# Performance work log

Measured on AMD Instinct MI355X. Metric: run time of the kernel, lower is better.

The kernel has to match this reference:

```python
"""One layer of a bidirectional hybrid encoder with parallel head groups, applied to two request groups that share one set of weights.

Per layer (pre-RMSNorm residual stream):
  h = RMSNorm(x); z = h @ w_in, whose columns are split into
    [Fourier group 256 | attention q 768 | k 256 | v 256]
  Fourier mixer  : Re(2-D orthonormal DFT over (positions, 64 channels)) in each of 4 channel groups, then a per-group linear map
  Attention mixer: GQA with 6 query heads and 2 kv heads (head_dim 128), per-head RMS QK-norm, 2-D axial rotary over the token grid,
                   bidirectional softmax over all positions, evaluated in 128-query blocks
  x += concat(fourier_out, attn_out) @ w_out
  x += CrossAttn(RMSNorm(x), RMSNorm(mem))     (4 heads, head_dim 256, QK-norm)
  x += relu(RMSNorm(x) @ w_up)^2 @ w_down
Inputs : x_prompt (BATCH, SEQ, D_MODEL), x_sample (DEC_BATCH, DEC_SEQ, D_MODEL),
         mem_prompt (BATCH, 256, D_MODEL), mem_sample (DEC_BATCH, 256, D_MODEL), weights stacked over DEPTH.
Outputs: (y_prompt (BATCH, SEQ, D_MODEL), y_sample (DEC_BATCH, DEC_SEQ, D_MODEL)).
"""
import jax, jax.numpy as jnp
from jax import lax
import numpy as np

D_MODEL = 1024
BATCH = 1
SEQ = 16384
DEPTH = 1
DEC_BATCH = 16
DEC_SEQ = 2048

GRID_W = 64
N_MEM = 256
F_GROUPS = 4
F_CH = 64
F_WIDTH = F_GROUPS * F_CH
HEAD_DIM = 128
N_Q_HEADS = 6
N_KV_HEADS = 2
Q_PER_KV = N_Q_HEADS // N_KV_HEADS
Q_WIDTH = N_Q_HEADS * HEAD_DIM
KV_WIDTH = N_KV_HEADS * HEAD_DIM
MIX_WIDTH = F_WIDTH + Q_WIDTH
IN_WIDTH = F_WIDTH + Q_WIDTH + 2 * KV_WIDTH
Q_BLOCK = 128
ROPE_AXIS_DIM = HEAD_DIM // 2
ROPE_THETA = 10000.0
X_HEADS = 4
X_HEAD_DIM = D_MODEL // X_HEADS
D_FF = 4 * D_MODEL
EPS = 1e-6


def rms_norm(x, g):
    xf = x.astype(jnp.float32)
    y = xf * lax.rsqrt(jnp.mean(xf * xf, axis=-1, keepdims=True) + EPS)
    return (y * g.astype(jnp.float32)).astype(x.dtype)


def axial_angles(n_tok):
    rows = n_tok // GRID_W
    r = jnp.repeat(jnp.arange(rows, dtype=jnp.float32), GRID_W)
    c = jnp.tile(jnp.arange(GRID_W, dtype=jnp.float32), rows)
    inv_freq = 1.0 / (ROPE_THETA ** (jnp.arange(0, ROPE_AXIS_DIM, 2, dtype=jnp.float32) / ROPE_AXIS_DIM))
    ang_r = r[:, None] * inv_freq[None, :]
    ang_c = c[:, None] * inv_freq[None, :]
    return (jnp.cos(ang_r)[:, None, :], jnp.sin(ang_r)[:, None, :],
            jnp.cos(ang_c)[:, None, :], jnp.sin(ang_c)[:, None, :])


def rotate(xp, cos, sin):
    half = xp.shape[-1] // 2
    a, b = xp[..., :half], xp[..., half:]
    return jnp.concatenate([a * cos - b * sin, b * cos + a * sin], axis=-1)


def axial_rope(x, angles):
    cr, sr, cc, sc = angles
    xf = x.astype(jnp.float32)
    out = jnp.concatenate([rotate(xf[..., :ROPE_AXIS_DIM], cr, sr),
                           rotate(xf[..., ROPE_AXIS_DIM:], cc, sc)], axis=-1)
    return out.astype(x.dtype)


def fourier_mixer(zf, w_f):
    b, s, _ = zf.shape
    zg = zf.reshape(b, s, F_GROUPS, F_CH).astype(jnp.float32)
    fr = jnp.fft.fft2(zg, axes=(1, 3), norm="ortho").real.astype(zf.dtype)
    out = jnp.einsum('bsgc,gcd->bsgd', fr, w_f)
    return out.reshape(b, s, F_WIDTH)


def block_gqa(q, k, v):
    b, s, _, d = q.shape
    nb = s // Q_BLOCK
    scale = 1.0 / np.sqrt(d).astype(np.float32)
    qb = q.reshape(b, nb, Q_BLOCK, N_KV_HEADS, Q_PER_KV, d).transpose(1, 0, 2, 3, 4, 5)
    kf = k.astype(jnp.float32)

    def one_block(qblk):
        sc = jnp.einsum('bqkgd,bskd->bkgqs', qblk.astype(jnp.float32), kf) * scale
        p = jax.nn.softmax(sc, axis=-1).astype(v.dtype)
        return jnp.einsum('bkgqs,bskd->bqkgd', p, v)

    ob = lax.map(one_block, qb)
    return ob.transpose(1, 0, 2, 3, 4, 5).reshape(b, s, N_Q_HEADS * d)


def memory_cross_attention(h, mem_n, w_cq, w_ckv, g_cq, g_ck, w_co):
    b, s, _ = h.shape
    m = mem_n.shape[1]
    q = rms_norm((h @ w_cq).reshape(b, s, X_HEADS, X_HEAD_DIM), g_cq)
    kv = mem_n @ w_ckv
    k = rms_norm(kv[..., :D_MODEL].reshape(b, m, X_HEADS, X_HEAD_DIM), g_ck)
    v = kv[..., D_MODEL:].reshape(b, m, X_HEADS, X_HEAD_DIM)
    scale = 1.0 / np.sqrt(X_HEAD_DIM).astype(np.float32)
    sc = jnp.einsum('bqhd,bmhd->bhqm', q.astype(jnp.float32), k.astype(jnp.float32)) * scale
    p = jax.nn.softmax(sc, axis=-1).astype(v.dtype)
    o = jnp.einsum('bhqm,bmhd->bqhd', p, v).reshape(b, s, D_MODEL)
    return o @ w_co


def encoder_layer(x, mem, angles, g_mix, w_in, w_fourier, g_q, g_k, w_out,
                  g_cross, g_mem, w_cq, w_ckv, g_cq, g_ck, w_co, g_mlp, w_up, w_down):
    b, s, _ = x.shape
    h = rms_norm(x, g_mix)
    z = h @ w_in
    zf = z[..., :F_WIDTH]
    zq = z[..., F_WIDTH:F_WIDTH + Q_WIDTH]
    zk = z[..., F_WIDTH + Q_WIDTH:F_WIDTH + Q_WIDTH + KV_WIDTH]
    zv = z[..., F_WIDTH + Q_WIDTH + KV_WIDTH:]
    f_out = fourier_mixer(zf, w_fourier)
    q = axial_rope(rms_norm(zq.reshape(b, s, N_Q_HEADS, HEAD_DIM), g_q), angles)
    k = axial_rope(rms_norm(zk.reshape(b, s, N_KV_HEADS, HEAD_DIM), g_k), angles)
    v = zv.reshape(b, s, N_KV_HEADS, HEAD_DIM)
    a_out = block_gqa(q, k, v)
    x = x + jnp.concatenate([f_out, a_out], axis=-1) @ w_out
    x = x + memory_cross_attention(rms_norm(x, g_cross), rms_norm(mem, g_mem),
                                   w_cq, w_ckv, g_cq, g_ck, w_co)
    u = jax.nn.relu(rms_norm(x, g_mlp) @ w_up)
    x = x + (u * u) @ w_down
    return x


def setup_inputs(seed: int = 0) -> dict:
    key = jax.random.key(seed)
    ks = jax.random.split(key, 24)
    f32 = jnp.float32

    def w(k, shape, fan_in, mult=1.0):
        return jax.random.normal(k, shape, f32) * (mult * fan_in ** -0.5)

    def gain(k, shape):
        return 1.0 + 0.02 * jax.random.normal(k, shape, f32)

    L = DEPTH
    return {
        "x_prompt": jax.random.normal(ks[0], (BATCH, SEQ, D_MODEL), f32),
        "x_sample": jax.random.normal(ks[1], (DEC_BATCH, DEC_SEQ, D_MODEL), f32),
        "mem_prompt": jax.random.normal(ks[2], (BATCH, N_MEM, D_MODEL), f32),
        "mem_sample": jax.random.normal(ks[3], (DEC_BATCH, N_MEM, D_MODEL), f32),
        "g_mix": gain(ks[4], (L, D_MODEL)),
        "w_in": w(ks[5], (L, D_MODEL, IN_WIDTH), D_MODEL),
        "w_fourier": w(ks[6], (L, F_GROUPS, F_CH, F_CH), F_CH),
        "g_q": gain(ks[7], (L, HEAD_DIM)),
        "g_k": gain(ks[8], (L, HEAD_DIM)),
        "w_out": w(ks[9], (L, MIX_WIDTH, D_MODEL), MIX_WIDTH, 0.5),
        "g_cross": gain(ks[10], (L, D_MODEL)),
        "g_mem": gain(ks[11], (L, D_MODEL)),
        "w_cq": w(ks[12], (L, D_MODEL, D_MODEL), D_MODEL),
        "w_ckv": w(ks[13], (L, D_MODEL, 2 * D_MODEL), D_MODEL),
        "g_cq": gain(ks[14], (L, X_HEAD_DIM)),
        "g_ck": gain(ks[15], (L, X_HEAD_DIM)),
        "w_co": w(ks[16], (L, D_MODEL, D_MODEL), D_MODEL, 0.5),
        "g_mlp": gain(ks[17], (L, D_MODEL)),
        "w_up": w(ks[18], (L, D_MODEL, D_FF), D_MODEL),
        "w_down": w(ks[19], (L, D_FF, D_MODEL), D_FF, 0.5),
    }


def reference(x_prompt, x_sample, mem_prompt, mem_sample, g_mix, w_in, w_fourier, g_q, g_k, w_out,
              g_cross, g_mem, w_cq, w_ckv, g_cq, g_ck, w_co, g_mlp, w_up, w_down):
    ang_p = axial_angles(x_prompt.shape[1])
    ang_s = axial_angles(x_sample.shape[1])
    yp = x_prompt
    ys = x_sample
    for l in range(DEPTH):
        p = (g_mix[l], w_in[l], w_fourier[l], g_q[l], g_k[l], w_out[l], g_cross[l], g_mem[l],
             w_cq[l], w_ckv[l], g_cq[l], g_ck[l], w_co[l], g_mlp[l], w_up[l], w_down[l])
        yp = encoder_layer(yp, mem_prompt, ang_p, *p)
        ys = encoder_layer(ys, mem_sample, ang_s, *p)
    return (yp, ys)
```

## Files before the change

### kernel.hip

```cpp
#include <hip/hip_runtime.h>
#include <hip/hip_cooperative_groups.h>
#include <cstdio>
#include <cstdint>
namespace cg = cooperative_groups;

#define LAS __attribute__((address_space(3)))
typedef unsigned short bf16_t;
typedef short bf16x8 __attribute__((ext_vector_type(8)));
typedef short s16x4 __attribute__((ext_vector_type(4)));
typedef float f32x4 __attribute__((ext_vector_type(4)));
typedef float f32x16 __attribute__((ext_vector_type(16)));
typedef unsigned u32x4 __attribute__((ext_vector_type(4)));

constexpr int DM = 1024, TP = 16384, TS = 32768, TT = TP + TS, SS_LEN = 2048, NMEMROWS = 17 * 256;
constexpr int NIN = 1792;
constexpr float EPS = 1e-6f;
constexpr size_t MiB = 1u << 20, KiB = 1024;
constexpr size_t WS_SS2 = 0, WS_SS3 = 196608;
constexpr size_t WS_ROPE = 512 * KiB;
constexpr size_t WS_F1P = 640 * KiB, WS_F2P = 768 * KiB, WS_F1S = 832 * KiB, WS_F2S = 840 * KiB;
constexpr size_t WS_WIN = 1 * MiB, WS_WOUT = WS_WIN + 3584 * KiB, WS_WCQ = WS_WOUT + 2 * MiB, WS_WCKV = WS_WCQ + 2 * MiB,
                 WS_WCO = WS_WCKV + 4 * MiB, WS_WUP = WS_WCO + 2 * MiB, WS_WDN = WS_WUP + 8 * MiB;
constexpr size_t WS_MN = 31 * MiB, WS_KC = WS_MN + 8704 * KiB, WS_VT = WS_KC + 8704 * KiB;
constexpr size_t SLOT_A = 64 * MiB, SLOT_B = 160 * MiB, SLOT_C = 256 * MiB, SLOT_D = 352 * MiB, SLOT_E = 448 * MiB;
// ... 393 lines not shown
    RESC(alB);
    WAITV4(); RAW_BAR();
    if (j + 3 < NT) AISSUE(j + 3);
    SBAR(); qkt(pA0, pA1, KPTR(j + 1), qr, r32, hi);
    finishSM(pB0, pB1, alB, l_reg, pa0, pa1, pa2, pa3); SBAR();
    pv_d0(o, VBASE(j), pa0, pa1, pa2, pa3); partialSM<ST>(pA0, pA1, m_reg, mnA, alA, negBC);
    RESC(alA);
  }
  WAITV0(); RAW_BAR();
  SBAR(); qkt(pB0, pB1, KPTR(NT - 1), qr, r32, hi);
  finishSM(pA0, pA1, alA, l_reg, pa0, pa1, pa2, pa3); SBAR();
  pv_d0(o, VBASE(NT - 2), pa0, pa1, pa2, pa3); partialSM<ST>(pB0, pB1, m_reg, mnB, alB, negBC);
  RESC(alB);
  finishSM(pB0, pB1, alB, l_reg, pa0, pa1, pa2, pa3); SBAR();
  pv_d0(o, VBASE(NT - 1), pa0, pa1, pa2, pa3);
  if (hi == 0) li_l[r32] = l_reg; asm volatile("s_waitcnt lgkmcnt(0)" ::: "memory");
  float rli[16];
#pragma unroll
  for (int r = 0; r < 16; ++r) rli[r] = __builtin_amdgcn_rcpf(li_l[crow(r, hi)]);
  bf16_t* Ow = Ob + (long)(wid * QBLK) * LDO;
#pragma unroll
  for (int r = 0; r < 16; ++r) { int orow = crow(r, hi);
    for (int d0 = 0; d0 < 4; ++d0) Ow[(long)orow * LDO + d0 * 32 + r32] = (bf16_t)f2bf(o[d0][r] * rli[r]); }
#undef AISSUE
#undef KPTR
#undef VBASE
#undef WAITV4
#undef WAITV0
#undef RESC
}

#define KSWZ16(row, colB) ((row) * 256 + ((colB) ^ (((row) & 15) << 4)))
typedef f32x4 S16[4][2];
constexpr int v16_off(int kk, int h, int db) { return kk * 8192 + h * 4096 + db * 256; }
__device__ __forceinline__ void qkt16(S16& s, const LAS unsigned char* Ks, const bf16x8 (&qf)[2][4], const int (&kb_dk)[4]) {
#pragma unroll
  for (int kb = 0; kb < 4; ++kb) { s[kb][0] = (f32x4){0.f, 0.f, 0.f, 0.f}; s[kb][1] = (f32x4){0.f, 0.f, 0.f, 0.f}; }
#pragma unroll
  for (int dk = 0; dk < 4; ++dk)
#pragma unroll
    for (int kb = 0; kb < 4; ++kb) { const bf16x8 kf = *reinterpret_cast<const LAS bf16x8*>(Ks + kb * 4096 + kb_dk[dk]);
      s[kb][0] = __builtin_amdgcn_mfma_f32_16x16x32_bf16(kf, qf[0][dk], s[kb][0], 0, 0, 0);
      s[kb][1] = __builtin_amdgcn_mfma_f32_16x16x32_bf16(kf, qf[1][dk], s[kb][1], 0, 0, 0); }
}
__device__ __forceinline__ void partialSM16(S16& s, float negBC) {
  (void)negBC;
#pragma unroll
  for (int kb = 0; kb < 2; ++kb)
#pragma unroll
    for (int qb = 0; qb < 2; ++qb)
#pragma unroll
      for (int r = 0; r < 4; ++r) s[kb][qb][r] = __builtin_amdgcn_exp2f(s[kb][qb][r]);
}
__device__ __forceinline__ void finishSM16(S16& s, float& l0, float& l1, bf16x8 (&pa)[2][2]) {
#pragma unroll
  for (int kb = 2; kb < 4; ++kb)
#pragma unroll
    for (int qb = 0; qb < 2; ++qb)
#pragma unroll
      for (int r = 0; r < 4; ++r) s[kb][qb][r] = __builtin_amdgcn_exp2f(s[kb][qb][r]);
  f32x4 a0 = (s[0][0] + s[1][0]) + (s[2][0] + s[3][0]), a1 = (s[0][1] + s[1][1]) + (s[2][1] + s[3][1]);
  l0 += (a0[0] + a0[1]) + (a0[2] + a0[3]); l1 += (a1[0] + a1[1]) + (a1[2] + a1[3]);
#pragma unroll
  for (int qb = 0; qb < 2; ++qb)
#pragma unroll
    for (int kk = 0; kk < 2; ++kk) { const f32x4 x = s[2 * kk][qb], y = s[2 * kk + 1][qb];
      u32x4 w = {cvtpk(x[0], x[1]), cvtpk(x[2], x[3]), cvtpk(y[0], y[1]), cvtpk(y[2], y[3])}; pa[qb][kk] = *reinterpret_cast<bf16x8*>(&w); }
}
template <int KK, int DQ> __device__ __forceinline__ void pv16_quad(f32x4 (&o)[2][8], int vb, const bf16x8 (&pa)[2][2]) {
  const s16x4 l0 = tr_read<v16_off(KK, 0, 4 * DQ + 0)>(vb), h0 = tr_read<v16_off(KK, 1, 4 * DQ + 0)>(vb), l1 = tr_read<v16_off(KK, 0, 4 * DQ + 1)>(vb), h1 = tr_read<v16_off(KK, 1, 4 * DQ + 1)>(vb);
  const s16x4 l2 = tr_read<v16_off(KK, 0, 4 * DQ + 2)>(vb), h2 = tr_read<v16_off(KK, 1, 4 * DQ + 2)>(vb), l3 = tr_read<v16_off(KK, 0, 4 * DQ + 3)>(vb), h3 = tr_read<v16_off(KK, 1, 4 * DQ + 3)>(vb);
  asm volatile("s_waitcnt lgkmcnt(0)" ::: "memory"); SBAR();
#define PK(L, H) (bf16x8){L[0], L[1], L[2], L[3], H[0], H[1], H[2], H[3]}
  o[0][4 * DQ + 0] = __builtin_amdgcn_mfma_f32_16x16x32_bf16(pa[0][KK], PK(l0, h0), o[0][4 * DQ + 0], 0, 0, 0);
  o[1][4 * DQ + 0] = __builtin_amdgcn_mfma_f32_16x16x32_bf16(pa[1][KK], PK(l0, h0), o[1][4 * DQ + 0], 0, 0, 0);
  o[0][4 * DQ + 1] = __builtin_amdgcn_mfma_f32_16x16x32_bf16(pa[0][KK], PK(l1, h1), o[0][4 * DQ + 1], 0, 0, 0);
  o[1][4 * DQ + 1] = __builtin_amdgcn_mfma_f32_16x16x32_bf16(pa[1][KK], PK(l1, h1), o[1][4 * DQ + 1], 0, 0, 0);
  o[0][4 * DQ + 2] = __builtin_amdgcn_mfma_f32_16x16x32_bf16(pa[0][KK], PK(l2, h2), o[0][4 * DQ + 2], 0, 0, 0);
  o[1][4 * DQ + 2] = __builtin_amdgcn_mfma_f32_16x16x32_bf16(pa[1][KK], PK(l2, h2), o[1][4 * DQ + 2], 0, 0, 0);
  o[0][4 * DQ + 3] = __builtin_amdgcn_mfma_f32_16x16x32_bf16(pa[0][KK], PK(l3, h3), o[0][4 * DQ + 3], 0, 0, 0);
  o[1][4 * DQ + 3] = __builtin_amdgcn_mfma_f32_16x16x32_bf16(pa[1][KK], PK(l3, h3), o[1][4 * DQ + 3], 0, 0, 0);
#undef PK
}
__device__ __forceinline__ void pv16(f32x4 (&o)[2][8], int vb, const bf16x8 (&pa)[2][2]) {
  pv16_quad<0, 0>(o, vb, pa); pv16_quad<0, 1>(o, vb, pa); pv16_quad<1, 0>(o, vb, pa); pv16_quad<1, 1>(o, vb, pa);
}
__device__ __forceinline__ void attn_body16(float negBC, const bf16_t* __restrict__ Qb, const bf16_t* __restrict__ Kh, const bf16_t* __restrict__ Vh,
                                            bf16_t* __restrict__ Ob, int seq, LAS unsigned char* lds, LAS unsigned char* scr, int wave_id) {
  const int tid = opaque_tid(wave_id), wid = wave_id, lane = tid & 63, c = lane & 15, g = lane >> 4;
  f32x4 o[2][8];
#pragma unroll
  for (int qb = 0; qb < 2; ++qb)
#pragma unroll
    for (int db = 0; db < 8; ++db) o[qb][db] = (f32x4){0.f, 0.f, 0.f, 0.f};
  float l0 = 0.f, l1 = 0.f;
  unsigned offK[2], offV[2];
#pragma unroll
  for (int i = 0; i < 2; ++i) { const int b = (i * 8 + wid) * 1024 + lane * 16;
    { const int row = b >> 8, colB = (b & 255) ^ ((row & 15) << 4); offK[i] = (unsigned)(row * LDK * 2 + colB); }
    { const int sub = b >> 8, within = b & 255, key = (sub >> 3) * 8 + ((within >> 5) & 1) * 4 + (within >> 6), col = (sub & 7) * 16 + (within & 31) / 2;
      offV[i] = (unsigned)((key * LDK + col) * 2); } }
  int kb_dk[4];
#pragma unroll
  for (int dk = 0; dk < 4; ++dk) kb_dk[dk] = c * 256 + (((4 * dk + g) ^ c) << 4);
  const int vb0 = (int)(uintptr_t)(lds + 16384) + (g >> 1) * 2048 + ((lane >> 2) & 3) * 64 + (g & 1) * 32 + (lane & 3) * 8;
#define AISSUE(t) do { const int _sl = (t) & 3; const char* _kp = (const char*)Kh + (size_t)(t) * (KVBLK * LDK * 2); const char* _vp = (const char*)Vh + (size_t)(t) * (KVBLK * LDK * 2); \
    _Pragma("unroll") for (int _i = 0; _i < 2; ++_i) { \
      __builtin_amdgcn_global_load_lds((const unsigned*)(_kp + offK[_i]), (LAS unsigned*)(lds + _sl * 32768 + (_i * 8 + wid) * 1024), 16, 0, 0); \
      __builtin_amdgcn_global_load_lds((const unsigned*)(_vp + offV[_i]), (LAS unsigned*)(lds + _sl * 32768 + 16384 + (_i * 8 + wid) * 1024), 16, 0, 0); } } while (0)
#define KPTR(t) ((const LAS unsigned char*)(lds + ((t) & 3) * 32768))
#define VBASE(t) (vb0 + ((t) & 3) * 32768)
#define WAITV4() asm volatile("s_waitcnt vmcnt(4)" ::: "memory")
#define WAITV0() asm volatile("s_waitcnt vmcnt(0)" ::: "memory")
  S16 sA, sB; bf16x8 pa[2][2]; const int NT = seq / KVBLK;
  AISSUE(0); AISSUE(1);
  bf16x8 qf[2][4];
#pragma unroll
  for (int qb = 0; qb < 2; ++qb)
#pragma unroll
    for (int dk = 0; dk < 4; ++dk) { const u32x4 w = *reinterpret_cast<const u32x4*>(Qb + (long)(wid * 32 + 16 * qb + c) * LDQ + 32 * dk + 8 * g);
      constexpr float C = SCALE * 1.4426950408889634f; u32x4 v;
#pragma unroll
      for (int e = 0; e < 4; ++e) { const float lo = __uint_as_float(w[e] << 16), hi = __uint_as_float(w[e] & 0xffff0000u); v[e] = (cvtpk(lo * C, hi * C) + 0x00080008u) & 0xFFF0FFF0u; }
      qf[qb][dk] = *reinterpret_cast<const bf16x8*>(&v); }
  WAITV0(); RAW_BAR();
  AISSUE(2);
  qkt16(sA, KPTR(0), qf, kb_dk); partialSM16(sA, negBC);
  for (int j = 1; j + 1 < NT; j += 2) {
    WAITV4(); RAW_BAR();
    AISSUE(j + 2);
    SBAR(); qkt16(sB, KPTR(j), qf, kb_dk);
    finishSM16(sA, l0, l1, pa); SBAR();
    pv16(o, VBASE(j - 1), pa); partialSM16(sB, negBC);
    WAITV4(); RAW_BAR();
    if (j + 3 < NT) AISSUE(j + 3);
    SBAR(); qkt16(sA, KPTR(j + 1), qf, kb_dk);
    finishSM16(sB, l0, l1, pa); SBAR();
    pv16(o, VBASE(j), pa); partialSM16(sA, negBC);
  }
  WAITV0(); RAW_BAR();
  SBAR(); qkt16(sB, KPTR(NT - 1), qf, kb_dk);
  finishSM16(sA, l0, l1, pa); SBAR();
  pv16(o, VBASE(NT - 2), pa); partialSM16(sB, negBC);
  finishSM16(sB, l0, l1, pa); SBAR();
  pv16(o, VBASE(NT - 1), pa);
  LAS float* Ls = (LAS float*)scr + wid * 128;
  Ls[(0 * 16 + c) * 4 + g] = l0; Ls[(1 * 16 + c) * 4 + g] = l1;
  asm volatile("s_waitcnt lgkmcnt(0)" ::: "memory");
#pragma unroll
  for (int qb = 0; qb < 2; ++qb)
#pragma unroll
    for (int r = 0; r < 4; ++r) { const f32x4 t = *reinterpret_cast<const LAS f32x4*>(&Ls[(qb * 16 + 4 * g + r) * 4]);
      const float rl = __builtin_amdgcn_rcpf((t[0] + t[1]) + (t[2] + t[3]));
      bf16_t* orow = Ob + (long)(wid * 32 + 16 * qb + 4 * g + r) * LDO + c;
#pragma unroll
      for (int db = 0; db < 8; ++db) orow[16 * db] = (bf16_t)f2bf(o[qb][db][r] * rl); }
  asm volatile("s_waitcnt lgkmcnt(0)" ::: "memory");
#undef AISSUE
#undef KPTR
#undef VBASE
#undef WAITV4
#undef WAITV0
}

__device__ __forceinline__ void dft_task(const bf16_t* __restrict__ src, long row0, int rstride, int NTlog, const bf16_t* __restrict__ F, int frow0, int ch,
                                         LAS unsigned char* vl, int lane, f32x16 (&o)[4]) {
  const int r32 = lane & 31, hi = lane >> 5, NT = 1 << NTlog, K = 2 * NT, ntile = K / 64;
  const int vb = (int)(uintptr_t)vl + v_rd_base(lane);
  const int cc = (lane & 15) * 8, key0 = lane >> 4;
#pragma unroll
  for (int d = 0; d < 4; ++d) o[d] = f32x16{};
  u32x4 st[16];
#define DFT_LOAD1(dst, kt_, i) do { const int kg = (kt_) * 64 + 4 * (i) + key0, ri = kg >> NTlog, tt = kg & (NT - 1); \
      dst = *(const u32x4*)(src + (size_t)(row0 + (long)tt * rstride) * 512 + ri * 256 + ch * 128 + cc); } while (0)
#pragma unroll
  for (int i = 0; i < 16; ++i) DFT_LOAD1(st[i], 0, i);
  for (int kt = 0; kt < ntile; ++kt) {
    constexpr int NPF = 6;
    u32x4 na[NPF];
    const bool more = kt + 1 < ntile;
    if (more) {
#pragma unroll
      for (int i = 0; i < NPF; ++i) DFT_LOAD1(na[i], kt + 1, i);
    }
    const bf16_t* Fp = F + (size_t)(frow0 + r32) * K + kt * 64 + 8 * hi;
    const bf16x8 pa0 = *(const bf16x8*)(Fp), pa1 = *(const bf16x8*)(Fp + 16), pa2 = *(const bf16x8*)(Fp + 32), pa3 = *(const bf16x8*)(Fp + 48);
#pragma unroll
    for (int i = 0; i < 16; ++i) *(LAS u32x4*)(vl + v_st(4 * i + key0, cc)) = st[i];
    asm volatile("s_waitcnt lgkmcnt(0)" ::: "memory");
    pv_d0(o, vb, pa0, pa1, pa2, pa3);
    if (more) {
#pragma unroll
      for (int i = 0; i < NPF; ++i) st[i] = na[i];
#pragma unroll
      for (int i = NPF; i < 16; ++i) DFT_LOAD1(st[i], kt + 1, i);
    }
  }
#undef DFT_LOAD1
}
}


#define XB_TMO      128
#define XB_XCNT(j)  (256  + 64 * (j))
#define XB_XSUB(j)  (1280 + 64 * (j))
#define XB_XGEN(j)  (2304 + 64 * (j))
#define XB_TOP      3328
#define XB_TOPGEN   3392
#define XCD_BAR_WORDS 3456
#define XB_SPIN_CAP (1u << 22)
// ... 99 lines not shown

__global__ void __launch_bounds__(512, 2) mega_fwd(Params p) {
    extern __shared__ __attribute__((aligned(16))) unsigned char lds_raw[];
    cg::grid_group grid = cg::this_grid();
    LAS unsigned char* lds = (LAS unsigned char*)lds_raw;
    LAS unsigned char* elds = lds + ELDS_OFF;
    const int tid = threadIdx.x, lane = tid & 63, wave = __builtin_amdgcn_readfirstlane(tid >> 6);
    const int G = gridDim.x, cb = blockIdx.x, gw = cb * 8 + wave, NGW = G * 8;
    unsigned char* ws = p.ws;
    const float *x_p = p.in[0], *x_s = p.in[1], *mem_p = p.in[2], *mem_s = p.in[3], *g_mix = p.in[4], *w_in = p.in[5], *w_f = p.in[6], *g_q = p.in[7], *g_k = p.in[8],
                *w_out = p.in[9], *g_cross = p.in[10], *g_mem = p.in[11], *w_cq = p.in[12], *w_ckv = p.in[13], *g_cq = p.in[14], *g_ck = p.in[15], *w_co = p.in[16],
                *g_mlp = p.in[17], *w_up = p.in[18], *w_down = p.in[19];
    float* out = p.out;
    if (tid < 8) ((LAS unsigned*)(lds + MISC_OFF))[tid] = 0u;
    __syncthreads();
    const XcdBarrier xbar = xcd_barrier_post((unsigned*)(ws + WS_BAR), (volatile LAS unsigned*)(lds + MISC_OFF));
#define GRID_BAR() xcd_barrier(xbar)
#define WSP(T, off) ((T*)(ws_launder(ws) + (off)))
#define SS2 WSP(float, WS_SS2)
#define SS3 WSP(float, WS_SS3)
#define ROPE WSP(float, WS_ROPE)
#define F1P WSP(bf16_t, WS_F1P)
#define F2P WSP(bf16_t, WS_F2P)
#define F1S WSP(bf16_t, WS_F1S)
#define F2S WSP(bf16_t, WS_F2S)
#define WIN WSP(bf16_t, WS_WIN)
#define WOUT WSP(bf16_t, WS_WOUT)
#define WCQ WSP(bf16_t, WS_WCQ)
#define WCKV WSP(bf16_t, WS_WCKV)
#define WCO WSP(bf16_t, WS_WCO)
#define WUP WSP(bf16_t, WS_WUP)
#define WDN WSP(bf16_t, WS_WDN)
#define MN WSP(bf16_t, WS_MN)
#define KC WSP(bf16_t, WS_KC)
#define VT WSP(bf16_t, WS_VT)
#define XN1 WSP(bf16_t, WS_XN1)
#define PB WSP(bf16_t, WS_PB)
#define TMP WSP(bf16_t, WS_TMP)
#define QB WSP(bf16_t, WS_QB)
#define KB WSP(bf16_t, WS_KB)
#define VB WSP(bf16_t, WS_VB)
#define MIX WSP(bf16_t, WS_MIX)
#define XB2 WSP(bf16_t, WS_XB2)
#define QC WSP(bf16_t, WS_QC)
#define PC WSP(bf16_t, WS_PC)
#define OC WSP(bf16_t, WS_OC)
#define XB3 WSP(bf16_t, WS_XB3)
#define HB WSP(bf16_t, WS_H)


    {
        if (cb < 32) {
            const int g = cb >> 3, ri = (cb >> 2) & 1, kq = cb & 3;
            LAS float* Wf_s = (LAS float*)lds; LAS float* M_s = (LAS float*)(lds + 16384); LAS float* T_s = (LAS float*)(lds + 16384 + 64 * 68 * 4);
            for (int i = tid; i < 4096; i += 512) Wf_s[i] = w_f[g * 4096 + i];
            if (tid < 64) { const float a = (float)tid / 32.f; T_s[tid] = ri == 0 ? cospif(a) * 0.125f : -sinpif(a) * 0.125f; }
            __syncthreads();
            { const int cp = tid >> 3, d0 = (tid & 7) * 8; float accm[8];
#pragma unroll
              for (int d = 0; d < 8; ++d) accm[d] = 0.f;
              for (int c = 0; c < 64; ++c) { const float t = T_s[(c * cp) & 63];
#pragma unroll
                  for (int d = 0; d < 8; ++d) accm[d] += t * Wf_s[c * 64 + d0 + d]; }
#pragma unroll
              for (int d = 0; d < 8; ++d) M_s[cp * 68 + d0 + d] = accm[d]; }
            __syncthreads();
            { const int k = kq * 256 + wave * 32 + (lane & 31), dh = lane >> 5; float wrow[64];
              const f32x4* wp = (const f32x4*)(w_in + (size_t)k * 1536 + g * 64);
#pragma unroll
              for (int i = 0; i < 16; ++i) { const f32x4 t = wp[i]; wrow[4 * i] = t[0]; wrow[4 * i + 1] = t[1]; wrow[4 * i + 2] = t[2]; wrow[4 * i + 3] = t[3]; }
              float fa[32];
#pragma unroll
              for (int d = 0; d < 32; ++d) fa[d] = 0.f;
#pragma unroll
              for (int c = 0; c < 64; ++c) { const LAS f32x4* mp = (const LAS f32x4*)(M_s + c * 68 + 32 * dh);
#pragma unroll
                  for (int d4 = 0; d4 < 8; ++d4) { const f32x4 m = mp[d4];
                      fa[4 * d4] += wrow[c] * m[0]; fa[4 * d4 + 1] += wrow[c] * m[1]; fa[4 * d4 + 2] += wrow[c] * m[2]; fa[4 * d4 + 3] += wrow[c] * m[3]; } }
#pragma unroll
              for (int d = 0; d < 32; ++d) WIN[(size_t)(ri * 256 + g * 64 + 32 * dh + d) * 1024 + k] = (bf16_t)f2bf(fa[d]); }
        }
        __syncthreads();
        LAS float* scr = (LAS float*)(lds + wave * 16384);
        constexpr int I_IN = 40 * 16, I_SQ = 32 * 16, I_CKV = 64 * 16, I_UP = 128 * 16, I_DN = 32 * 64;
        constexpr int NNOW = I_IN + I_CKV, NLATER = 3 * I_SQ + I_UP + I_DN;
        for (int it = gw; it < NNOW + (G == 256 ? 0 : NLATER); it += NGW) {
            int r = it;
            if (r < I_IN) { tr_item<1>(w_in + 256, 1536, 1280, 1024, nullptr, WIN, scr, r, lane); continue; } r -= I_IN;
            if (r < I_CKV) { tr_item<0>(w_ckv, 2048, 2048, 1024, nullptr, WCKV, scr, r, lane); continue; } r -= I_CKV;
            if (r < I_SQ) { tr_item<0>(w_out, 1024, 1024, 1024, nullptr, WOUT, scr, r, lane); continue; } r -= I_SQ;
            if (r < I_SQ) { tr_item<0>(w_cq, 1024, 1024, 1024, g_cross, WCQ, scr, r, lane); continue; } r -= I_SQ;
            if (r < I_SQ) { tr_item<0>(w_co, 1024, 1024, 1024, nullptr, WCO, scr, r, lane); continue; } r -= I_SQ;
            if (r < I_UP) { tr_item<0>(w_up, 4096, 4096, 1024, g_mlp, WUP, scr, r, lane); continue; } r -= I_UP;
            tr_item<0>(w_down, 1024, 1024, 4096, nullptr, WDN, scr, r, lane);
        }
        for (int m = gw; m < TT; m += 8 * NGW) {
            if (m + 7 * NGW < TT) {
                const float* xr[8]; bf16_t* orw[8];
#pragma unroll
                for (int r = 0; r < 8; ++r) { const int mr = m + r * NGW; xr[r] = mr < TP ? x_p + (size_t)mr * DM : x_s + (size_t)(mr - TP) * DM; orw[r] = XN1 + (size_t)mr * DM; }
                rms_rows_to_bf16<8>(xr, g_mix, orw, lane);
            } else {
                for (int mr = m; mr < TT; mr += NGW) { const float* xr[1] = {mr < TP ? x_p + (size_t)mr * DM : x_s + (size_t)(mr - TP) * DM}; bf16_t* orw[1] = {XN1 + (size_t)mr * DM};
                    rms_rows_to_bf16<1>(xr, g_mix, orw, lane); }
            }
        }
        for (int mm = gw; mm < NMEMROWS; mm += NGW) { const float* xr[1] = {mm < 256 ? mem_p + (size_t)mm * DM : mem_s + (size_t)(mm - 256) * DM}; bf16_t* orw[1] = {MN + (size_t)mm * DM};
            rms_rows_to_bf16<1>(xr, g_mem, orw, lane); }
        for (int i = cb * 512 + tid; i < 118784 + 98304; i += G * 512) {
            int r = i;
            if (r < 65536) { F1P[r] = (bf16_t)f2bf(f1_val(r >> 8, r & 255, 128)); continue; } r -= 65536;
            if (r < 32768) { F2P[r] = (bf16_t)f2bf(f2_val(r >> 8, r & 255, 128, 0.0078125f)); continue; } r -= 32768;
            if (r < 4096) { F1S[r] = (bf16_t)f2bf(f1_val(r >> 6, r & 63, 32)); continue; } r -= 4096;
            if (r < 8192) { F2S[r] = (bf16_t)f2bf(f2_val(r >> 7, r & 127, 64, 0.022097086912079608f)); continue; } r -= 8192;
            if (r < 8192) { const int v = r >> 5, j = r & 31; const float inv = 1.0f / powf(10000.f, (float)(2 * j) / 64.f); const float ang = (float)v * inv;
                ROPE[2 * r] = cosf(ang); ROPE[2 * r + 1] = sinf(ang); continue; } r -= 8192;
            SS2[r] = 0.f;
        }
    }
    grid.sync();

    {
        pg8::PolP1 S{(const char*)ws, G, cb};
        pg8::EpiP1 E{PB, QB, KB, VB, KC, VT, g_q, g_k, g_ck, ROPE};
        pg8::gemm_phase(wave, lds, elds, S, E, 1024, 1024, 1024);
    }
    if (G == 256 && cb >= 200) {
        const int tl = opaque_tid(wave), lane = tl & 63; LAS float* scr = (LAS float*)(lds + wave * 16384);
        constexpr int I_SQ = 32 * 16, I_UP = 128 * 16, I_DN = 32 * 64;
        for (int it = (cb - 200) * 8 + wave; it < 3 * I_SQ + I_UP + I_DN; it += 56 * 8) {
            int r = it;
            if (r < I_SQ) { tr_item<0>(w_out, 1024, 1024, 1024, nullptr, WOUT, scr, r, lane); continue; } r -= I_SQ;
            if (r < I_SQ) { tr_item<0>(w_cq, 1024, 1024, 1024, g_cross, WCQ, scr, r, lane); continue; } r -= I_SQ;
            if (r < I_SQ) { tr_item<0>(w_co, 1024, 1024, 1024, nullptr, WCO, scr, r, lane); continue; } r -= I_SQ;
            if (r < I_UP) { tr_item<0>(w_up, 4096, 4096, 1024, g_mlp, WUP, scr, r, lane); continue; } r -= I_UP;
            tr_item<0>(w_down, 1024, 1024, 4096, nullptr, WDN, scr, r, lane);
        }
    }
    GRID_BAR();

    {
        const int tl = opaque_tid(wave), lane = tl & 63;
        LAS unsigned char* vl = lds + wave * 16384;
        const int r32 = lane & 31, hi = lane >> 5;
        for (int tau = gw; tau < 2048 + 4096; tau += NGW) {
            int ch, w, t2, N2, Slog; long base; const bf16_t* F; int NTlog;
            if (tau < 2048) { ch = tau & 1; w = (tau >> 1) & 7; t2 = tau >> 4; base = 0; N2 = 128; Slog = 14; F = F1P; NTlog = 7; }
            else { const int t = tau - 2048; ch = t & 1; w = (t >> 1) & 1; t2 = (t >> 2) & 63; base = TP + (long)(t >> 8) * SS_LEN; N2 = 64; Slog = 11; F = F1S; NTlog = 5; }
            f32x16 o[4];
            att::dft_task(PB, base + t2, N2, NTlog, F, 32 * w, ch, vl, lane, o);
#pragma unroll
            for (int pp = 0; pp < 2; ++pp)
#pragma unroll
                for (int j = 0; j < 4; ++j) { const int s1 = 16 * w + 8 * pp + 4 * hi + j; const int mm = (s1 * t2) & ((1 << Slog) - 1);
                    const float a = 2.f * (float)mm / (float)(1 << Slog); const float c = cospif(a), s = sinpif(a);
                    bf16_t* dp = TMP + (size_t)(base + (long)s1 * N2 + t2) * 512 + ch * 128 + r32;
#pragma unroll
                    for (int d0 = 0; d0 < 4; ++d0) { const float re = o[d0][8 * pp + j], im = o[d0][8 * pp + 4 + j];
                        dp[d0 * 32] = (bf16_t)f2bf(re * c + im * s); dp[256 + d0 * 32] = (bf16_t)f2bf(im * c - re * s); } }
        }
    }
    GRID_BAR();

    {
        const int tl = opaque_tid(wave), lane = tl & 63;
        LAS unsigned char* vl = lds + wave * 16384;
        const int r32 = lane & 31, hi = lane >> 5;
        for (int it = 0; ; ++it) {
            int tau;
            if (NGW == 2048) { if (gw < 1024) { if (it > 0) break; tau = gw; } else { if (it > 1) break; tau = gw + it * 1024; } }
            else { tau = gw + it * NGW; if (tau >= 1024 + 2048) break; }
            int ch, rb, s1, N1, N2; long base; const bf16_t* F; int NTlog;
            if (tau < 1024) { ch = tau & 1; rb = (tau >> 1) & 3; s1 = tau >> 3; base = 0; N1 = 128; N2 = 128; F = F2P; NTlog = 7; }
            else { const int t = tau - 1024; ch = t & 1; rb = (t >> 1) & 1; s1 = (t >> 2) & 31; base = TP + (long)(t >> 7) * SS_LEN; N1 = 32; N2 = 64; F = F2S; NTlog = 6; }
            f32x16 o[4];
            att::dft_task(TMP, base + (long)s1 * N2, 1, NTlog, F, 32 * rb, ch, vl, lane, o);
#pragma unroll
            for (int r = 0; r < 16; ++r) { const int s2 = 32 * rb + att::crow(r, hi); bf16_t* dp = MIX + (size_t)(base + s1 + (long)N1 * s2) * 1024 + ch * 128 + r32;
#pragma unroll
                for (int d0 = 0; d0 < 4; ++d0) dp[d0 * 32] = (bf16_t)f2bf(o[d0][r]); }
        }
        __syncthreads();
        float gqm = fmaxf(fabsf(g_q[lane]), fabsf(g_q[lane + 64])), gkm = fmaxf(fabsf(g_k[lane]), fabsf(g_k[lane + 64]));
#pragma unroll
        for (int o = 1; o < 64; o <<= 1) { gqm = fmaxf(gqm, __shfl_xor(gqm, o)); gkm = fmaxf(gkm, __shfl_xor(gkm, o)); }
        const float BC = 128.f * 1.02f * gqm * gkm * (att::SCALE * 1.4426950408889634f);
        const bool use_static = BC < 60.f;
        const float negBC = -BC;
        const int nun = (G == 256) ? (cb < 128 ? 2 : 7) : (1152 - cb + G - 1) / G;
        for (int iu = 0; iu < nun; ++iu) {
// ... 112 lines not shown
```

Before: 2.718 ms.

## Compute softmax row sums via MFMA, and reschedule weight transposes before the GEMM phase

The attention kernel now accumulates softmax denominators with extra MFMAs against a ones vector instead of scalar adds and a cross-lane LDS reduction. P is masked to match the bf16 precision used in the PV MFMA. Separately, all weight-transpose work moves back into the first phase instead of overlapping it with the first GEMM on spare blocks. The Fourier weight-fold loop is rewritten as scalar per-output accumulation with a 65-float padded LDS stride, and RMSNorm batching drops from 8 rows to 4. The changes trade extra MFMA work and a longer prologue for fewer VALU ops and less LDS traffic.

```diff
diff --git a/kernel.hip b/kernel.hip
--- a/kernel.hip
+++ b/kernel.hip
@@ -469,20 +469,19 @@
 #pragma unroll
       for (int r = 0; r < 4; ++r) s[kb][qb][r] = __builtin_amdgcn_exp2f(s[kb][qb][r]);
 }
-__device__ __forceinline__ void finishSM16(S16& s, float& l0, float& l1, bf16x8 (&pa)[2][2]) {
+__device__ __forceinline__ void finishSM16(S16& s, bf16x8 (&pa)[2][2]) {
 #pragma unroll
   for (int kb = 2; kb < 4; ++kb)
 #pragma unroll
     for (int qb = 0; qb < 2; ++qb)
 #pragma unroll
       for (int r = 0; r < 4; ++r) s[kb][qb][r] = __builtin_amdgcn_exp2f(s[kb][qb][r]);
-  f32x4 a0 = (s[0][0] + s[1][0]) + (s[2][0] + s[3][0]), a1 = (s[0][1] + s[1][1]) + (s[2][1] + s[3][1]);
-  l0 += (a0[0] + a0[1]) + (a0[2] + a0[3]); l1 += (a1[0] + a1[1]) + (a1[2] + a1[3]);
 #pragma unroll
   for (int qb = 0; qb < 2; ++qb)
 #pragma unroll
     for (int kk = 0; kk < 2; ++kk) { const f32x4 x = s[2 * kk][qb], y = s[2 * kk + 1][qb];
-      u32x4 w = {cvtpk(x[0], x[1]), cvtpk(x[2], x[3]), cvtpk(y[0], y[1]), cvtpk(y[2], y[3])}; pa[qb][kk] = *reinterpret_cast<bf16x8*>(&w); }
+      u32x4 w = {cvtpk(x[0], x[1]), cvtpk(x[2], x[3]), cvtpk(y[0], y[1]), cvtpk(y[2], y[3])}; w = w & 0xFFF0FFF0u;
+      pa[qb][kk] = *reinterpret_cast<bf16x8*>(&w); }
 }
 template <int KK, int DQ> __device__ __forceinline__ void pv16_quad(f32x4 (&o)[2][8], int vb, const bf16x8 (&pa)[2][2]) {
   const s16x4 l0 = tr_read<v16_off(KK, 0, 4 * DQ + 0)>(vb), h0 = tr_read<v16_off(KK, 1, 4 * DQ + 0)>(vb), l1 = tr_read<v16_off(KK, 0, 4 * DQ + 1)>(vb), h1 = tr_read<v16_off(KK, 1, 4 * DQ + 1)>(vb);
@@ -499,8 +498,12 @@
   o[1][4 * DQ + 3] = __builtin_amdgcn_mfma_f32_16x16x32_bf16(pa[1][KK], PK(l3, h3), o[1][4 * DQ + 3], 0, 0, 0);
 #undef PK
 }
-__device__ __forceinline__ void pv16(f32x4 (&o)[2][8], int vb, const bf16x8 (&pa)[2][2]) {
-  pv16_quad<0, 0>(o, vb, pa); pv16_quad<0, 1>(o, vb, pa); pv16_quad<1, 0>(o, vb, pa); pv16_quad<1, 1>(o, vb, pa);
+__device__ __forceinline__ void pv16(f32x4 (&o)[2][8], f32x4 (&lacc)[2], int vb, const bf16x8 (&pa)[2][2]) {
+  pv16_quad<0, 0>(o, vb, pa); pv16_quad<0, 1>(o, vb, pa);
+  const bf16x8 ones = {(short)0x3F80, (short)0x3F80, (short)0x3F80, (short)0x3F80, (short)0x3F80, (short)0x3F80, (short)0x3F80, (short)0x3F80};
+  lacc[0] = __builtin_amdgcn_mfma_f32_16x16x32_bf16(pa[0][0], ones, lacc[0], 0, 0, 0); lacc[1] = __builtin_amdgcn_mfma_f32_16x16x32_bf16(pa[1][0], ones, lacc[1], 0, 0, 0);
+  lacc[0] = __builtin_amdgcn_mfma_f32_16x16x32_bf16(pa[0][1], ones, lacc[0], 0, 0, 0); lacc[1] = __builtin_amdgcn_mfma_f32_16x16x32_bf16(pa[1][1], ones, lacc[1], 0, 0, 0);
+  pv16_quad<1, 0>(o, vb, pa); pv16_quad<1, 1>(o, vb, pa);
 }
 __device__ __forceinline__ void attn_body16(float negBC, const bf16_t* __restrict__ Qb, const bf16_t* __restrict__ Kh, const bf16_t* __restrict__ Vh,
                                             bf16_t* __restrict__ Ob, int seq, LAS unsigned char* lds, LAS unsigned char* scr, int wave_id) {
@@ -510,7 +513,7 @@
   for (int qb = 0; qb < 2; ++qb)
 #pragma unroll
     for (int db = 0; db < 8; ++db) o[qb][db] = (f32x4){0.f, 0.f, 0.f, 0.f};
-  float l0 = 0.f, l1 = 0.f;
+  f32x4 lacc[2] = {(f32x4){0.f, 0.f, 0.f, 0.f}, (f32x4){0.f, 0.f, 0.f, 0.f}};
   unsigned offK[2], offV[2];
 #pragma unroll
   for (int i = 0; i < 2; ++i) { const int b = (i * 8 + wid) * 1024 + lane * 16;
@@ -547,32 +550,28 @@
     WAITV4(); RAW_BAR();
     AISSUE(j + 2);
     SBAR(); qkt16(sB, KPTR(j), qf, kb_dk);
-    finishSM16(sA, l0, l1, pa); SBAR();
-    pv16(o, VBASE(j - 1), pa); partialSM16(sB, negBC);
+    finishSM16(sA, pa); SBAR();
+    pv16(o, lacc, VBASE(j - 1), pa); partialSM16(sB, negBC);
     WAITV4(); RAW_BAR();
     if (j + 3 < NT) AISSUE(j + 3);
     SBAR(); qkt16(sA, KPTR(j + 1), qf, kb_dk);
-    finishSM16(sB, l0, l1, pa); SBAR();
-    pv16(o, VBASE(j), pa); partialSM16(sA, negBC);
+    finishSM16(sB, pa); SBAR();
+    pv16(o, lacc, VBASE(j), pa); partialSM16(sA, negBC);
   }
   WAITV0(); RAW_BAR();
   SBAR(); qkt16(sB, KPTR(NT - 1), qf, kb_dk);
-  finishSM16(sA, l0, l1, pa); SBAR();
-  pv16(o, VBASE(NT - 2), pa); partialSM16(sB, negBC);
-  finishSM16(sB, l0, l1, pa); SBAR();
-  pv16(o, VBASE(NT - 1), pa);
-  LAS float* Ls = (LAS float*)scr + wid * 128;
-  Ls[(0 * 16 + c) * 4 + g] = l0; Ls[(1 * 16 + c) * 4 + g] = l1;
-  asm volatile("s_waitcnt lgkmcnt(0)" ::: "memory");
+  finishSM16(sA, pa); SBAR();
+  pv16(o, lacc, VBASE(NT - 2), pa); partialSM16(sB, negBC);
+  finishSM16(sB, pa); SBAR();
+  pv16(o, lacc, VBASE(NT - 1), pa);
+  (void)scr;
 #pragma unroll
   for (int qb = 0; qb < 2; ++qb)
 #pragma unroll
-    for (int r = 0; r < 4; ++r) { const f32x4 t = *reinterpret_cast<const LAS f32x4*>(&Ls[(qb * 16 + 4 * g + r) * 4]);
-      const float rl = __builtin_amdgcn_rcpf((t[0] + t[1]) + (t[2] + t[3]));
+    for (int r = 0; r < 4; ++r) { const float rl = __builtin_amdgcn_rcpf(lacc[qb][r]);
       bf16_t* orow = Ob + (long)(wid * 32 + 16 * qb + 4 * g + r) * LDO + c;
 #pragma unroll
       for (int db = 0; db < 8; ++db) orow[16 * db] = (bf16_t)f2bf(o[qb][db][r] * rl); }
-  asm volatile("s_waitcnt lgkmcnt(0)" ::: "memory");
 #undef AISSUE
 #undef KPTR
 #undef VBASE
@@ -778,7 +777,7 @@
     {
         if (cb < 32) {
             const int g = cb >> 3, ri = (cb >> 2) & 1, kq = cb & 3;
-            LAS float* Wf_s = (LAS float*)lds; LAS float* M_s = (LAS float*)(lds + 16384); LAS float* T_s = (LAS float*)(lds + 16384 + 64 * 68 * 4);
+            LAS float* Wf_s = (LAS float*)lds; LAS float* M_s = (LAS float*)(lds + 16384); LAS float* T_s = (LAS float*)(lds + 16384 + 64 * 65 * 4);
             for (int i = tid; i < 4096; i += 512) Wf_s[i] = w_f[g * 4096 + i];
             if (tid < 64) { const float a = (float)tid / 32.f; T_s[tid] = ri == 0 ? cospif(a) * 0.125f : -sinpif(a) * 0.125f; }
             __syncthreads();
@@ -789,43 +788,37 @@
 #pragma unroll
                   for (int d = 0; d < 8; ++d) accm[d] += t * Wf_s[c * 64 + d0 + d]; }
 #pragma unroll
-              for (int d = 0; d < 8; ++d) M_s[cp * 68 + d0 + d] = accm[d]; }
+              for (int d = 0; d < 8; ++d) M_s[cp * 65 + d0 + d] = accm[d]; }
             __syncthreads();
             { const int k = kq * 256 + wave * 32 + (lane & 31), dh = lane >> 5; float wrow[64];
               const f32x4* wp = (const f32x4*)(w_in + (size_t)k * 1536 + g * 64);
 #pragma unroll
               for (int i = 0; i < 16; ++i) { const f32x4 t = wp[i]; wrow[4 * i] = t[0]; wrow[4 * i + 1] = t[1]; wrow[4 * i + 2] = t[2]; wrow[4 * i + 3] = t[3]; }
-              float fa[32];
-#pragma unroll
-              for (int d = 0; d < 32; ++d) fa[d] = 0.f;
-#pragma unroll
-              for (int c = 0; c < 64; ++c) { const LAS f32x4* mp = (const LAS f32x4*)(M_s + c * 68 + 32 * dh);
-#pragma unroll
-                  for (int d4 = 0; d4 < 8; ++d4) { const f32x4 m = mp[d4];
-                      fa[4 * d4] += wrow[c] * m[0]; fa[4 * d4 + 1] += wrow[c] * m[1]; fa[4 * d4 + 2] += wrow[c] * m[2]; fa[4 * d4 + 3] += wrow[c] * m[3]; } }
-#pragma unroll
-              for (int d = 0; d < 32; ++d) WIN[(size_t)(ri * 256 + g * 64 + 32 * dh + d) * 1024 + k] = (bf16_t)f2bf(fa[d]); }
+              for (int d = 0; d < 32; ++d) { float a = 0.f;
+#pragma unroll
+                  for (int c = 0; c < 64; ++c) a += wrow[c] * M_s[c * 65 + 32 * dh + d];
+                  WIN[(size_t)(ri * 256 + g * 64 + 32 * dh + d) * 1024 + k] = (bf16_t)f2bf(a); } }
         }
         __syncthreads();
         LAS float* scr = (LAS float*)(lds + wave * 16384);
         constexpr int I_IN = 40 * 16, I_SQ = 32 * 16, I_CKV = 64 * 16, I_UP = 128 * 16, I_DN = 32 * 64;
-        constexpr int NNOW = I_IN + I_CKV, NLATER = 3 * I_SQ + I_UP + I_DN;
-        for (int it = gw; it < NNOW + (G == 256 ? 0 : NLATER); it += NGW) {
+        constexpr int NITEMS = I_IN + 3 * I_SQ + I_CKV + I_UP + I_DN;
+        for (int it = gw; it < NITEMS; it += NGW) {
             int r = it;
             if (r < I_IN) { tr_item<1>(w_in + 256, 1536, 1280, 1024, nullptr, WIN, scr, r, lane); continue; } r -= I_IN;
-            if (r < I_CKV) { tr_item<0>(w_ckv, 2048, 2048, 1024, nullptr, WCKV, scr, r, lane); continue; } r -= I_CKV;
             if (r < I_SQ) { tr_item<0>(w_out, 1024, 1024, 1024, nullptr, WOUT, scr, r, lane); continue; } r -= I_SQ;
             if (r < I_SQ) { tr_item<0>(w_cq, 1024, 1024, 1024, g_cross, WCQ, scr, r, lane); continue; } r -= I_SQ;
             if (r < I_SQ) { tr_item<0>(w_co, 1024, 1024, 1024, nullptr, WCO, scr, r, lane); continue; } r -= I_SQ;
+            if (r < I_CKV) { tr_item<0>(w_ckv, 2048, 2048, 1024, nullptr, WCKV, scr, r, lane); continue; } r -= I_CKV;
             if (r < I_UP) { tr_item<0>(w_up, 4096, 4096, 1024, g_mlp, WUP, scr, r, lane); continue; } r -= I_UP;
             tr_item<0>(w_down, 1024, 1024, 4096, nullptr, WDN, scr, r, lane);
         }
-        for (int m = gw; m < TT; m += 8 * NGW) {
-            if (m + 7 * NGW < TT) {
-                const float* xr[8]; bf16_t* orw[8];
-#pragma unroll
-                for (int r = 0; r < 8; ++r) { const int mr = m + r * NGW; xr[r] = mr < TP ? x_p + (size_t)mr * DM : x_s + (size_t)(mr - TP) * DM; orw[r] = XN1 + (size_t)mr * DM; }
-                rms_rows_to_bf16<8>(xr, g_mix, orw, lane);
+        for (int m = gw; m < TT; m += 4 * NGW) {
+            if (m + 3 * NGW < TT) {
+                const float* xr[4]; bf16_t* orw[4];
+#pragma unroll
+                for (int r = 0; r < 4; ++r) { const int mr = m + r * NGW; xr[r] = mr < TP ? x_p + (size_t)mr * DM : x_s + (size_t)(mr - TP) * DM; orw[r] = XN1 + (size_t)mr * DM; }
+                rms_rows_to_bf16<4>(xr, g_mix, orw, lane);
             } else {
                 for (int mr = m; mr < TT; mr += NGW) { const float* xr[1] = {mr < TP ? x_p + (size_t)mr * DM : x_s + (size_t)(mr - TP) * DM}; bf16_t* orw[1] = {XN1 + (size_t)mr * DM};
                     rms_rows_to_bf16<1>(xr, g_mix, orw, lane); }
@@ -850,18 +843,6 @@
         pg8::PolP1 S{(const char*)ws, G, cb};
         pg8::EpiP1 E{PB, QB, KB, VB, KC, VT, g_q, g_k, g_ck, ROPE};
         pg8::gemm_phase(wave, lds, elds, S, E, 1024, 1024, 1024);
-    }
-    if (G == 256 && cb >= 200) {
-        const int tl = opaque_tid(wave), lane = tl & 63; LAS float* scr = (LAS float*)(lds + wave * 16384);
-        constexpr int I_SQ = 32 * 16, I_UP = 128 * 16, I_DN = 32 * 64;
-        for (int it = (cb - 200) * 8 + wave; it < 3 * I_SQ + I_UP + I_DN; it += 56 * 8) {
-            int r = it;
-            if (r < I_SQ) { tr_item<0>(w_out, 1024, 1024, 1024, nullptr, WOUT, scr, r, lane); continue; } r -= I_SQ;
-            if (r < I_SQ) { tr_item<0>(w_cq, 1024, 1024, 1024, g_cross, WCQ, scr, r, lane); continue; } r -= I_SQ;
-            if (r < I_SQ) { tr_item<0>(w_co, 1024, 1024, 1024, nullptr, WCO, scr, r, lane); continue; } r -= I_SQ;
-            if (r < I_UP) { tr_item<0>(w_up, 4096, 4096, 1024, g_mlp, WUP, scr, r, lane); continue; } r -= I_UP;
-            tr_item<0>(w_down, 1024, 1024, 4096, nullptr, WDN, scr, r, lane);
-        }
     }
     GRID_BAR();
 
```

After: 2.704 ms. No clear change (-0.5%).

## Move deferred weight transposes into prologue, add wave priority in attention loop

Applied to the files above, without the earlier changes.

The weight transposes for w_out, w_cq, w_co, w_up and w_down were previously deferred and run by blocks 200+ alongside the first GEMM phase. They now all run in the prologue before the grid sync, with w_ckv reordered after the square weights. The Fourier weight-fold inner loop is rewritten as scalar dot products over an LDS matrix padded to 65 floats per row instead of 68. The RMSNorm row batch drops from 8 to 4 rows. Upper waves in the attention loop get raised priority via s_setprio. This puts more serial work before the first sync and removes the overlap with the GEMM, so it risks a longer prologue in exchange for a simpler schedule.

```diff
diff --git a/kernel.hip b/kernel.hip
--- a/kernel.hip
+++ b/kernel.hip
@@ -543,6 +543,7 @@
   WAITV0(); RAW_BAR();
   AISSUE(2);
   qkt16(sA, KPTR(0), qf, kb_dk); partialSM16(sA, negBC);
+  if (wid >= 4) __builtin_amdgcn_s_setprio(1);
   for (int j = 1; j + 1 < NT; j += 2) {
     WAITV4(); RAW_BAR();
     AISSUE(j + 2);
@@ -561,6 +562,7 @@
   pv16(o, VBASE(NT - 2), pa); partialSM16(sB, negBC);
   finishSM16(sB, l0, l1, pa); SBAR();
   pv16(o, VBASE(NT - 1), pa);
+  __builtin_amdgcn_s_setprio(0);
   LAS float* Ls = (LAS float*)scr + wid * 128;
   Ls[(0 * 16 + c) * 4 + g] = l0; Ls[(1 * 16 + c) * 4 + g] = l1;
   asm volatile("s_waitcnt lgkmcnt(0)" ::: "memory");
@@ -778,7 +780,7 @@
     {
         if (cb < 32) {
             const int g = cb >> 3, ri = (cb >> 2) & 1, kq = cb & 3;
-            LAS float* Wf_s = (LAS float*)lds; LAS float* M_s = (LAS float*)(lds + 16384); LAS float* T_s = (LAS float*)(lds + 16384 + 64 * 68 * 4);
+            LAS float* Wf_s = (LAS float*)lds; LAS float* M_s = (LAS float*)(lds + 16384); LAS float* T_s = (LAS float*)(lds + 16384 + 64 * 65 * 4);
             for (int i = tid; i < 4096; i += 512) Wf_s[i] = w_f[g * 4096 + i];
             if (tid < 64) { const float a = (float)tid / 32.f; T_s[tid] = ri == 0 ? cospif(a) * 0.125f : -sinpif(a) * 0.125f; }
             __syncthreads();
@@ -789,43 +791,37 @@
 #pragma unroll
                   for (int d = 0; d < 8; ++d) accm[d] += t * Wf_s[c * 64 + d0 + d]; }
 #pragma unroll
-              for (int d = 0; d < 8; ++d) M_s[cp * 68 + d0 + d] = accm[d]; }
+              for (int d = 0; d < 8; ++d) M_s[cp * 65 + d0 + d] = accm[d]; }
             __syncthreads();
             { const int k = kq * 256 + wave * 32 + (lane & 31), dh = lane >> 5; float wrow[64];
               const f32x4* wp = (const f32x4*)(w_in + (size_t)k * 1536 + g * 64);
 #pragma unroll
               for (int i = 0; i < 16; ++i) { const f32x4 t = wp[i]; wrow[4 * i] = t[0]; wrow[4 * i + 1] = t[1]; wrow[4 * i + 2] = t[2]; wrow[4 * i + 3] = t[3]; }
-              float fa[32];
-#pragma unroll
-              for (int d = 0; d < 32; ++d) fa[d] = 0.f;
-#pragma unroll
-              for (int c = 0; c < 64; ++c) { const LAS f32x4* mp = (const LAS f32x4*)(M_s + c * 68 + 32 * dh);
-#pragma unroll
-                  for (int d4 = 0; d4 < 8; ++d4) { const f32x4 m = mp[d4];
-                      fa[4 * d4] += wrow[c] * m[0]; fa[4 * d4 + 1] += wrow[c] * m[1]; fa[4 * d4 + 2] += wrow[c] * m[2]; fa[4 * d4 + 3] += wrow[c] * m[3]; } }
-#pragma unroll
-              for (int d = 0; d < 32; ++d) WIN[(size_t)(ri * 256 + g * 64 + 32 * dh + d) * 1024 + k] = (bf16_t)f2bf(fa[d]); }
+              for (int d = 0; d < 32; ++d) { float a = 0.f;
+#pragma unroll
+                  for (int c = 0; c < 64; ++c) a += wrow[c] * M_s[c * 65 + 32 * dh + d];
+                  WIN[(size_t)(ri * 256 + g * 64 + 32 * dh + d) * 1024 + k] = (bf16_t)f2bf(a); } }
         }
         __syncthreads();
         LAS float* scr = (LAS float*)(lds + wave * 16384);
         constexpr int I_IN = 40 * 16, I_SQ = 32 * 16, I_CKV = 64 * 16, I_UP = 128 * 16, I_DN = 32 * 64;
-        constexpr int NNOW = I_IN + I_CKV, NLATER = 3 * I_SQ + I_UP + I_DN;
-        for (int it = gw; it < NNOW + (G == 256 ? 0 : NLATER); it += NGW) {
+        constexpr int NITEMS = I_IN + 3 * I_SQ + I_CKV + I_UP + I_DN;
+        for (int it = gw; it < NITEMS; it += NGW) {
             int r = it;
             if (r < I_IN) { tr_item<1>(w_in + 256, 1536, 1280, 1024, nullptr, WIN, scr, r, lane); continue; } r -= I_IN;
-            if (r < I_CKV) { tr_item<0>(w_ckv, 2048, 2048, 1024, nullptr, WCKV, scr, r, lane); continue; } r -= I_CKV;
             if (r < I_SQ) { tr_item<0>(w_out, 1024, 1024, 1024, nullptr, WOUT, scr, r, lane); continue; } r -= I_SQ;
             if (r < I_SQ) { tr_item<0>(w_cq, 1024, 1024, 1024, g_cross, WCQ, scr, r, lane); continue; } r -= I_SQ;
             if (r < I_SQ) { tr_item<0>(w_co, 1024, 1024, 1024, nullptr, WCO, scr, r, lane); continue; } r -= I_SQ;
+            if (r < I_CKV) { tr_item<0>(w_ckv, 2048, 2048, 1024, nullptr, WCKV, scr, r, lane); continue; } r -= I_CKV;
             if (r < I_UP) { tr_item<0>(w_up, 4096, 4096, 1024, g_mlp, WUP, scr, r, lane); continue; } r -= I_UP;
             tr_item<0>(w_down, 1024, 1024, 4096, nullptr, WDN, scr, r, lane);
         }
-        for (int m = gw; m < TT; m += 8 * NGW) {
-            if (m + 7 * NGW < TT) {
-                const float* xr[8]; bf16_t* orw[8];
-#pragma unroll
-                for (int r = 0; r < 8; ++r) { const int mr = m + r * NGW; xr[r] = mr < TP ? x_p + (size_t)mr * DM : x_s + (size_t)(mr - TP) * DM; orw[r] = XN1 + (size_t)mr * DM; }
-                rms_rows_to_bf16<8>(xr, g_mix, orw, lane);
+        for (int m = gw; m < TT; m += 4 * NGW) {
+            if (m + 3 * NGW < TT) {
+                const float* xr[4]; bf16_t* orw[4];
+#pragma unroll
+                for (int r = 0; r < 4; ++r) { const int mr = m + r * NGW; xr[r] = mr < TP ? x_p + (size_t)mr * DM : x_s + (size_t)(mr - TP) * DM; orw[r] = XN1 + (size_t)mr * DM; }
+                rms_rows_to_bf16<4>(xr, g_mix, orw, lane);
             } else {
                 for (int mr = m; mr < TT; mr += NGW) { const float* xr[1] = {mr < TP ? x_p + (size_t)mr * DM : x_s + (size_t)(mr - TP) * DM}; bf16_t* orw[1] = {XN1 + (size_t)mr * DM};
                     rms_rows_to_bf16<1>(xr, g_mix, orw, lane); }
@@ -850,18 +846,6 @@
         pg8::PolP1 S{(const char*)ws, G, cb};
         pg8::EpiP1 E{PB, QB, KB, VB, KC, VT, g_q, g_k, g_ck, ROPE};
         pg8::gemm_phase(wave, lds, elds, S, E, 1024, 1024, 1024);
-    }
-    if (G == 256 && cb >= 200) {
-        const int tl = opaque_tid(wave), lane = tl & 63; LAS float* scr = (LAS float*)(lds + wave * 16384);
-        constexpr int I_SQ = 32 * 16, I_UP = 128 * 16, I_DN = 32 * 64;
-        for (int it = (cb - 200) * 8 + wave; it < 3 * I_SQ + I_UP + I_DN; it += 56 * 8) {
-            int r = it;
-            if (r < I_SQ) { tr_item<0>(w_out, 1024, 1024, 1024, nullptr, WOUT, scr, r, lane); continue; } r -= I_SQ;
-            if (r < I_SQ) { tr_item<0>(w_cq, 1024, 1024, 1024, g_cross, WCQ, scr, r, lane); continue; } r -= I_SQ;
-            if (r < I_SQ) { tr_item<0>(w_co, 1024, 1024, 1024, nullptr, WCO, scr, r, lane); continue; } r -= I_SQ;
-            if (r < I_UP) { tr_item<0>(w_up, 4096, 4096, 1024, g_mlp, WUP, scr, r, lane); continue; } r -= I_UP;
-            tr_item<0>(w_down, 1024, 1024, 4096, nullptr, WDN, scr, r, lane);
-        }
     }
     GRID_BAR();
 
```

After: 2.659 ms. 2.2% less time.
